# Optimization experiments

Hardware: AMD Instinct MI355X
Metric: run time of the kernel (lower is better)

The kernel has to match this reference:

```python
"""Two-layer hybrid decoder trunk (YOCO-style dual path) over all SEQ positions.

Layer 0 (self-decoder): pre-RMSNorm -> one combined input projection whose columns are
  partitioned into [differential-attention q | k | v | memory-query | SiLU gate].
  Differential attention (6 heads, q1/q2/k1/k2 of 64 dims, values of 128 dims, QK-norm,
  partial rotary on the first 16 dims, learned lambda, per-head sub-RMSNorm) and a 4-head
  cross-attention into 256 memory tokens are concatenated, multiplied by SiLU(gate)
  and sent through one output projection; residual add.
Shared K/V: after the last mixer-A layer the residual stream is RMS-normalised and projected
  once into the stick-breaking keys/values, reused by every mixer-B layer.
Layer 1 (cross-decoder): pre-RMSNorm -> combined projection [stick-breaking q | memory-query |
  SiLU gate]; causal stick-breaking attention (12 heads, strictly causal, log-space cumsum)
  on the shared K/V, memory cross-attention, concatenation, gate, output projection, residual.

Inputs: x (BATCH, SEQ, D_MODEL) f32, mem (BATCH, 256, D_MODEL) f32, positions (BATCH, SEQ) int32,
  plus parameters. Output: (BATCH, SEQ, D_MODEL).
"""
import math
import jax, jax.numpy as jnp
from jax import lax

D_MODEL = 1024
BATCH = 2
SEQ = 8192
DEPTH = 2

HEAD_DIM = 64
N_A_LAYERS = DEPTH // 2
N_B_LAYERS = DEPTH - N_A_LAYERS
MAIN_W = (3 * D_MODEL) // 4
DIFF_HEADS = MAIN_W // (2 * HEAD_DIM)
DIFF_W = DIFF_HEADS * 2 * HEAD_DIM
SB_HEADS = MAIN_W // HEAD_DIM
SB_W = SB_HEADS * HEAD_DIM
MEM_HEADS = 4
MEM_LEN = 256
MEM_W = D_MODEL - MAIN_W
MEM_HEAD_DIM = MEM_W // MEM_HEADS
MIX_W = DIFF_W + MEM_W
A_IN = 3 * DIFF_W + MEM_W + MIX_W
B_IN = SB_W + MEM_W + MIX_W
ROPE_DIM = HEAD_DIM // 4
ROPE_THETA = 500000.0
BLOCK = 128
EPS = 1e-6


def rms_norm(x, g):
    xf = x.astype(jnp.float32)
    y = xf * lax.rsqrt(jnp.mean(xf * xf, axis=-1, keepdims=True) + EPS)
    return (y * g.astype(jnp.float32)).astype(x.dtype)


def rope_cos_sin(positions):
    inv = ROPE_THETA ** (-jnp.arange(0, ROPE_DIM, 2, dtype=jnp.float32) / ROPE_DIM)
    ang = positions.astype(jnp.float32)[..., None] * inv
    return jnp.cos(ang), jnp.sin(ang)


def apply_partial_rope(x, cos, sin):
    half = ROPE_DIM // 2
    c = cos[:, :, None, None, :].astype(x.dtype)
    s = sin[:, :, None, None, :].astype(x.dtype)
    x1 = x[..., :half]
    x2 = x[..., half:ROPE_DIM]
    return jnp.concatenate([x1 * c - x2 * s, x2 * c + x1 * s, x[..., ROPE_DIM:]], axis=-1)


def diff_attention(q, k, v, lam):
    S = q.shape[3]
    scale = HEAD_DIM ** -0.5
    outs = []
    for i in range(S // BLOCK):
        s0, s1 = i * BLOCK, (i + 1) * BLOCK
        sc = jnp.einsum('bchqd,bchkd->bchqk', q[:, :, :, s0:s1], k[:, :, :, :s1]).astype(jnp.float32) * scale
        mask = (s0 + jnp.arange(BLOCK))[:, None] >= jnp.arange(s1)[None, :]
        p = jax.nn.softmax(jnp.where(mask, sc, -jnp.inf), axis=-1)
        w = p[:, 0] - lam * p[:, 1]
        outs.append(jnp.einsum('bhqk,bhkd->bhqd', w.astype(v.dtype), v[:, :, :s1]))
    return jnp.concatenate(outs, axis=2)


def stick_breaking_attention(q, k, v):
    S = q.shape[2]
    scale = HEAD_DIM ** -0.5
    outs = []
    for i in range(S // BLOCK):
        s0, s1 = i * BLOCK, (i + 1) * BLOCK
        z = jnp.einsum('bhqd,bhkd->bhqk', q[:, :, s0:s1], k[:, :, :s1]).astype(jnp.float32) * scale
        mask = (s0 + jnp.arange(BLOCK))[:, None] > jnp.arange(s1)[None, :]
        log_beta = jax.nn.log_sigmoid(z)
        log_1m = jnp.where(mask, jax.nn.log_sigmoid(-z), 0.0)
        suffix = lax.cumsum(log_1m, axis=3, reverse=True) - log_1m
        a = jnp.exp(jnp.where(mask, log_beta + suffix, -jnp.inf))
        outs.append(jnp.einsum('bhqk,bhkd->bhqd', a.astype(v.dtype), v[:, :, :s1]))
    return jnp.concatenate(outs, axis=2)


def memory_attention(qm, mem, l, mem_norm, mem_w_kv, mem_q_norm, mem_k_norm):
    B, S, _ = qm.shape
    M = mem.shape[1]
    kvm = rms_norm(mem, mem_norm[l]) @ mem_w_kv[l]
    km, vm = jnp.split(kvm, 2, axis=-1)
    km = rms_norm(km.reshape(B, M, MEM_HEADS, MEM_HEAD_DIM), mem_k_norm[l])
    vm = vm.reshape(B, M, MEM_HEADS, MEM_HEAD_DIM)
    qh = rms_norm(qm.reshape(B, S, MEM_HEADS, MEM_HEAD_DIM), mem_q_norm[l])
    sc = jnp.einsum('bshd,bmhd->bhsm', qh, km).astype(jnp.float32) * (MEM_HEAD_DIM ** -0.5)
    p = jax.nn.softmax(sc, axis=-1)
    o = jnp.einsum('bhsm,bmhd->bshd', p.astype(vm.dtype), vm)
    return o.reshape(B, S, MEM_W)


def setup_inputs(seed: int = 0) -> dict:
    key = jax.random.key(seed)
    ks = jax.random.split(key, 24)
    nrm = lambda k, shape: jax.random.normal(k, shape, jnp.float32)
    gain = lambda k, shape: 1.0 + 0.02 * nrm(k, shape)
    s_in = D_MODEL ** -0.5
    return {
        "x": nrm(ks[0], (BATCH, SEQ, D_MODEL)),
        "mem": nrm(ks[1], (BATCH, MEM_LEN, D_MODEL)),
        "positions": jnp.broadcast_to(jnp.arange(SEQ, dtype=jnp.int32), (BATCH, SEQ)),
        "a_norm": gain(ks[2], (N_A_LAYERS, D_MODEL)),
        "a_w_in": nrm(ks[3], (N_A_LAYERS, D_MODEL, A_IN)) * s_in,
        "a_q_norm": gain(ks[4], (N_A_LAYERS, HEAD_DIM)),
        "a_k_norm": gain(ks[5], (N_A_LAYERS, HEAD_DIM)),
        "a_lambda_q1": 0.1 * nrm(ks[6], (N_A_LAYERS, HEAD_DIM)),
        "a_lambda_k1": 0.1 * nrm(ks[7], (N_A_LAYERS, HEAD_DIM)),
        "a_lambda_q2": 0.1 * nrm(ks[8], (N_A_LAYERS, HEAD_DIM)),
        "a_lambda_k2": 0.1 * nrm(ks[9], (N_A_LAYERS, HEAD_DIM)),
        "a_subln": gain(ks[10], (N_A_LAYERS, 2 * HEAD_DIM)),
        "a_w_out": nrm(ks[11], (N_A_LAYERS, MIX_W, D_MODEL)) * (MIX_W ** -0.5),
        "kv_norm": gain(ks[12], (D_MODEL,)),
        "w_kv_shared": nrm(ks[13], (D_MODEL, 2 * SB_W)) * s_in,
        "b_norm": gain(ks[14], (N_B_LAYERS, D_MODEL)),
        "b_w_in": nrm(ks[15], (N_B_LAYERS, D_MODEL, B_IN)) * s_in,
        "b_w_out": nrm(ks[16], (N_B_LAYERS, MIX_W, D_MODEL)) * (MIX_W ** -0.5),
        "mem_norm": gain(ks[17], (DEPTH, D_MODEL)),
        "mem_w_kv": nrm(ks[18], (DEPTH, D_MODEL, 2 * MEM_W)) * s_in,
        "mem_q_norm": gain(ks[19], (DEPTH, MEM_HEAD_DIM)),
        "mem_k_norm": gain(ks[20], (DEPTH, MEM_HEAD_DIM)),
    }


def reference(x, mem, positions, a_norm, a_w_in, a_q_norm, a_k_norm, a_lambda_q1, a_lambda_k1,
              a_lambda_q2, a_lambda_k2, a_subln, a_w_out, kv_norm, w_kv_shared, b_norm, b_w_in,
              b_w_out, mem_norm, mem_w_kv, mem_q_norm, mem_k_norm):
    B, S, D = x.shape
    cos, sin = rope_cos_sin(positions)
    k_sb = v_sb = None
    for i in range(DEPTH):
        if i < N_A_LAYERS:
            l = i
            h = rms_norm(x, a_norm[l])
            proj = h @ a_w_in[l]
            q, k, v, qm, gate = jnp.split(
                proj, [DIFF_W, 2 * DIFF_W, 3 * DIFF_W, 3 * DIFF_W + MEM_W], axis=-1)
            q = apply_partial_rope(rms_norm(q.reshape(B, S, 2, DIFF_HEADS, HEAD_DIM), a_q_norm[l]), cos, sin)
            k = apply_partial_rope(rms_norm(k.reshape(B, S, 2, DIFF_HEADS, HEAD_DIM), a_k_norm[l]), cos, sin)
            q = q.transpose(0, 2, 3, 1, 4)
            k = k.transpose(0, 2, 3, 1, 4)
            v = v.reshape(B, S, DIFF_HEADS, 2 * HEAD_DIM).transpose(0, 2, 1, 3)
            lambda_init = 0.8 - 0.6 * math.exp(-0.3 * i)
            lam = (jnp.exp(jnp.sum(a_lambda_q1[l] * a_lambda_k1[l]).astype(jnp.float32))
                   - jnp.exp(jnp.sum(a_lambda_q2[l] * a_lambda_k2[l]).astype(jnp.float32))
                   + lambda_init)
            o = diff_attention(q, k, v, lam).transpose(0, 2, 1, 3)
            o = (rms_norm(o, a_subln[l]) * (1.0 - lambda_init)).reshape(B, S, DIFF_W)
            om = memory_attention(qm, mem, i, mem_norm, mem_w_kv, mem_q_norm, mem_k_norm)
            y = jnp.concatenate([o, om], axis=-1) * jax.nn.silu(gate)
            x = x + y @ a_w_out[l]
        else:
            j = i - N_A_LAYERS
            if i == N_A_LAYERS:
                kv = rms_norm(x, kv_norm) @ w_kv_shared
                k_s, v_s = jnp.split(kv, 2, axis=-1)
                k_sb = k_s.reshape(B, S, SB_HEADS, HEAD_DIM).transpose(0, 2, 1, 3)
                v_sb = v_s.reshape(B, S, SB_HEADS, HEAD_DIM).transpose(0, 2, 1, 3)
            h = rms_norm(x, b_norm[j])
            proj = h @ b_w_in[j]
            q, qm, gate = jnp.split(proj, [SB_W, SB_W + MEM_W], axis=-1)
            q = q.reshape(B, S, SB_HEADS, HEAD_DIM).transpose(0, 2, 1, 3)
            o = stick_breaking_attention(q, k_sb, v_sb).transpose(0, 2, 1, 3).reshape(B, S, SB_W)
            om = memory_attention(qm, mem, i, mem_norm, mem_w_kv, mem_q_norm, mem_k_norm)
            y = jnp.concatenate([o, om], axis=-1) * jax.nn.silu(gate)
            x = x + y @ b_w_out[j]
    return x
```

## Files before the change

kernel.hip:

```cpp
#include <hip/hip_runtime.h>
#include <hip/hip_cooperative_groups.h>
#include <cstdio>
#include <cmath>
#include <cstring>
namespace cg = cooperative_groups;

typedef unsigned short bf16_t;
typedef short bf16x8 __attribute__((ext_vector_type(8)));
typedef short bf16x4 __attribute__((ext_vector_type(4)));
typedef float f32x16 __attribute__((ext_vector_type(16)));
typedef float f32x4 __attribute__((ext_vector_type(4)));
typedef float f32x2 __attribute__((ext_vector_type(2)));
typedef unsigned u32x4 __attribute__((ext_vector_type(4)));
typedef unsigned u32x2 __attribute__((ext_vector_type(2)));
typedef __bf16 bf2_t __attribute__((ext_vector_type(2)));

#define DI __device__ __forceinline__
#define MFMA32(a, b, c) __builtin_amdgcn_mfma_f32_32x32x16_bf16((a), (b), (c), 0, 0, 0)

constexpr int SEQ = 8192, DM = 1024, NTOK = 16384, NP = 3584;
constexpr int NT = 512;
constexpr float EPS = 1e-6f;
constexpr int LDS_ELEMS = 2 * 512 * 72;
constexpr int LDS_BYTES = LDS_ELEMS * 2 + 16;

struct Seg { const float* src; const float* gain; bf16_t* dst; int ld; int col0; int ncols; int pad; };

struct Params {
  const float* x; const float* mem; const int* pos;
  const float* a_q_norm; const float* a_k_norm; const float* lq1; const float* lk1; const float* lq2; const float* lk2; const float* a_subln;
  const float* mem_q_norm; const float* mem_k_norm;
  float* out;
  bf16_t* xb; bf16_t* memb; bf16_t* P; bf16_t* Vt; bf16_t* y;
  bf16_t* Ksb; bf16_t* W1t; bf16_t* W2t; bf16_t* W3t; bf16_t* W4t; bf16_t* Wmt; bf16_t* Km; bf16_t* Vmt;
  float* ssq0; float* ssq1; float* ssqm; float* cs; int* ctr;
  Seg seg[8];
  float inv[8];
};

DI unsigned pk2(float a, float b) { f32x2 v = {a, b}; bf2_t r = __builtin_convertvector(v, bf2_t); return __builtin_bit_cast(unsigned, r); }
DI bf16_t f2bf(float a) { return (bf16_t)(pk2(a, 0.f) & 0xffffu); }
DI float bflo(unsigned w) { return __uint_as_float(w << 16); }
DI float bfhi(unsigned w) { return __uint_as_float(w & 0xffff0000u); }
DI int crow(int reg, int h) { return (reg & 3) + 8 * (reg >> 2) + 4 * h; }
DI int perm16(int kk) { return ((kk >> 2) & 1) * 8 + (kk >> 3) * 4 + (kk & 3); }
DI bf16x8 pack8(const float* v) {
  u32x4 w; w.x = pk2(v[0], v[1]); w.y = pk2(v[2], v[3]); w.z = pk2(v[4], v[5]); w.w = pk2(v[6], v[7]);
  return __builtin_bit_cast(bf16x8, w);
}
DI int opaque_tid() { int t = threadIdx.x; asm volatile("" : "+v"(t)); return t; }
typedef unsigned u32x2v __attribute__((ext_vector_type(2)));
DI float xhalf(float v, int h) {
  const u32x2v rr = __builtin_amdgcn_permlane32_swap(__float_as_uint(v), __float_as_uint(v), false, false);
  return h ? __uint_as_float(rr.x) : __uint_as_float(rr.y);
}
DI f32x16 zero16() { f32x16 z; for (int i = 0; i < 16; ++i) z[i] = 0.f; return z; }

__device__ void phase0(const Params& p, bf16_t* smem) {
  const int tid = opaque_tid(), lane = tid & 63, wid = tid >> 6, nb = gridDim.x, bid = blockIdx.x;
  for (int row0 = (bid * 8 + wid) * 2; row0 < NTOK + 512; row0 += nb * 16) {
    f32x4 v[2][4];
#pragma unroll
    for (int q = 0; q < 2; ++q) {
      const int row = row0 + q;
      const float* src = (row < NTOK) ? p.x + (size_t)row * DM : p.mem + (size_t)(row - NTOK) * DM;
#pragma unroll
      for (int j = 0; j < 4; ++j) v[q][j] = *(const f32x4*)(src + 256 * j + 4 * lane);
    }
#pragma unroll
    for (int q = 0; q < 2; ++q) {
      const int row = row0 + q;
      bf16_t* dst; float* sq;
      if (row < NTOK) { dst = p.xb + (size_t)row * DM; sq = p.ssq0 + (size_t)row * 16; }
      else { const int r2 = row - NTOK; dst = p.memb + (size_t)r2 * DM; sq = p.ssqm + (size_t)r2 * 16; }
#pragma unroll
      for (int j = 0; j < 4; ++j) {
        const f32x4 t = v[q][j];
        float s = t.x * t.x + t.y * t.y + t.z * t.z + t.w * t.w;
        u32x2 w; w.x = pk2(t.x, t.y); w.y = pk2(t.z, t.w);
        *(u32x2*)(dst + 256 * j + 4 * lane) = w;
        s += __shfl_xor(s, 1); s += __shfl_xor(s, 2); s += __shfl_xor(s, 4); s += __shfl_xor(s, 8);
        if ((lane & 15) == 0) sq[4 * j + (lane >> 4)] = s;
      }
    }
  }
  for (int i = bid * NT + tid; i < NTOK * 8; i += nb * NT) {
    const int token = i >> 3, f = i & 7;
    const float ang = (float)p.pos[token] * p.inv[f];
    double rev = (double)ang * 0.15915494309189535;
    rev -= floor(rev);
    const double q4 = rint(rev * 4.0);
    const double a = (rev - q4 * 0.25) * 6.283185307179586;
    const int q = ((int)q4) & 3;
    const double a2 = a * a;
    double sn = -1.0 / 39916800.0; sn = sn * a2 + 1.0 / 362880.0; sn = sn * a2 - 1.0 / 5040.0; sn = sn * a2 + 1.0 / 120.0; sn = sn * a2 - 1.0 / 6.0; sn = sn * a2 + 1.0; sn *= a;
    double cn = 1.0 / 479001600.0; cn = cn * a2 - 1.0 / 3628800.0; cn = cn * a2 + 1.0 / 40320.0; cn = cn * a2 - 1.0 / 720.0; cn = cn * a2 + 1.0 / 24.0; cn = cn * a2 - 0.5; cn = cn * a2 + 1.0;
    double c, s;
    if (q == 0) { c = cn; s = sn; } else if (q == 1) { c = -sn; s = cn; } else if (q == 2) { c = -cn; s = -sn; } else { c = sn; s = -cn; }
    p.cs[(size_t)token * 16 + f] = (float)c;
    p.cs[(size_t)token * 16 + 8 + f] = (float)s;
  }
  {
    f32x4 nv[2]; float ng[2]; bf16_t* ndst = nullptr;
    auto fetch = [&](int t) {
      int ct = t >> 4; const int k0 = (t & 15) * 64;
      int si = 0;
      while (ct >= (p.seg[si].ncols >> 6)) { ct -= (p.seg[si].ncols >> 6); ++si; }
      const Seg sg = p.seg[si];
      const int n0 = ct * 64;
#pragma unroll
      for (int j = 0; j < 2; ++j) {
        const int i = tid + NT * j, kr = i >> 4, c4 = i & 15;
        nv[j] = *(const f32x4*)(sg.src + (size_t)(k0 + kr) * sg.ld + sg.col0 + n0 + c4 * 4);
        ng[j] = sg.gain ? sg.gain[k0 + kr] : 1.f;
      }
      ndst = sg.dst + (size_t)(n0 + (tid >> 3)) * DM + k0 + (tid & 7) * 8;
    };
    if (bid < 2560) fetch(bid);
    for (int t = bid; t < 2560; t += nb) {
      const f32x4 v0 = nv[0], v1 = nv[1]; const float g0 = ng[0], g1 = ng[1]; bf16_t* dst = ndst;
      if (t + nb < 2560) fetch(t + nb);
      __syncthreads();
      {
        const int kr = tid >> 4, c4 = tid & 15;
        smem[(c4 * 4 + 0) * 72 + kr] = f2bf(v0.x * g0); smem[(c4 * 4 + 1) * 72 + kr] = f2bf(v0.y * g0);
        smem[(c4 * 4 + 2) * 72 + kr] = f2bf(v0.z * g0); smem[(c4 * 4 + 3) * 72 + kr] = f2bf(v0.w * g0);
        smem[(c4 * 4 + 0) * 72 + kr + 32] = f2bf(v1.x * g1); smem[(c4 * 4 + 1) * 72 + kr + 32] = f2bf(v1.y * g1);
        smem[(c4 * 4 + 2) * 72 + kr + 32] = f2bf(v1.z * g1); smem[(c4 * 4 + 3) * 72 + kr + 32] = f2bf(v1.w * g1);
      }
      __syncthreads();
      *(u32x4*)dst = *(const u32x4*)(smem + (tid >> 3) * 72 + (tid & 7) * 8);
    }
  }
  __syncthreads();
}

template <int MT>
DI void gemm_core(const bf16_t* __restrict__ Wt, const bf16_t* __restrict__ X, int n0, int m0, f32x16 (&acc)[2][MT], bf16_t* smem) {
  const int tid = opaque_tid(), lane = tid & 63, wid = tid >> 6, wn = wid >> 1, wm = wid & 1, r = lane & 31, h = lane >> 5;
  bf16_t* Ws = smem;
  bf16_t* Xs = smem + 2 * 256 * 72;
  const char* wub = (const char*)(Wt + (size_t)n0 * DM);
  const char* xub = (const char*)(X + (size_t)m0 * DM);
  const unsigned voff = (unsigned)(((tid >> 3) * DM + (tid & 7) * 8) * 2);
#define GLD_W(i, k) (*(const u32x4*)(wub + ((size_t)(i) * 64 * DM * 2 + (size_t)(k) * 128) + voff))
#define GLD_X(i, k) (*(const u32x4*)(xub + ((size_t)(i) * 64 * DM * 2 + (size_t)(k) * 128) + voff))
  const int so = (tid >> 3) * 72 + (tid & 7) * 8;
  u32x4 wr[4], xr[MT];
#pragma unroll
  for (int i = 0; i < 4; ++i) wr[i] = GLD_W(i, 0);
#pragma unroll
  for (int i = 0; i < MT; ++i) xr[i] = GLD_X(i, 0);
  __syncthreads();
#pragma unroll
  for (int i = 0; i < 4; ++i) *(u32x4*)(Ws + so + i * 64 * 72) = wr[i];
#pragma unroll
  for (int i = 0; i < MT; ++i) *(u32x4*)(Xs + so + i * 64 * 72) = xr[i];
#pragma unroll
  for (int i = 0; i < 4; ++i) wr[i] = GLD_W(i, 1);
#pragma unroll
  for (int i = 0; i < MT; ++i) xr[i] = GLD_X(i, 1);
  __syncthreads();
  const int ao = (wn * 64 + r) * 72 + h * 8, bo = (wm * (MT * 32) + r) * 72 + h * 8;
  for (int kt = 0; kt < 16; ++kt) {
    const int cur = (kt & 1) * 256 * 72, nxt = ((kt + 1) & 1) * 256 * 72;
#pragma unroll
    for (int s = 0; s < 4; ++s) {
      bf16x8 a[2], b[MT];
#pragma unroll
      for (int nt = 0; nt < 2; ++nt) a[nt] = *(const bf16x8*)(Ws + cur + ao + nt * 32 * 72 + s * 16);
#pragma unroll
      for (int mt = 0; mt < MT; ++mt) b[mt] = *(const bf16x8*)(Xs + cur + bo + mt * 32 * 72 + s * 16);
      if (kt + 1 < 16) {
        *(u32x4*)(Ws + nxt + so + s * 64 * 72) = wr[s];
        if (s < MT) *(u32x4*)(Xs + nxt + so + s * 64 * 72) = xr[s < MT ? s : 0];
        if (kt + 2 < 16) {
          wr[s] = GLD_W(s, kt + 2);
          if (s < MT) xr[s < MT ? s : 0] = GLD_X(s, kt + 2);
        }
      }
#pragma unroll
      for (int nt = 0; nt < 2; ++nt)
#pragma unroll
        for (int mt = 0; mt < MT; ++mt) acc[nt][mt] = MFMA32(a[nt], b[mt], acc[nt][mt]);
    }
    __syncthreads();
  }
}

DI float row_rinv(const float* ssq, int token) {
  const f32x4* q = (const f32x4*)(ssq + (size_t)token * 16);
  const f32x4 a = q[0], b = q[1], c = q[2], d = q[3];
  const float s = ((a.x + a.y) + (a.z + a.w)) + ((b.x + b.y) + (b.z + b.w)) + ((c.x + c.y) + (c.z + c.w)) + ((d.x + d.y) + (d.z + d.w));
  return rsqrtf(s * (1.f / 1024.f) + EPS);
}

enum { EK_QKROPE = 0, EK_NORM = 1, EK_PLAIN = 2, EK_VT = 3, EK_SILU = 4, EK_VBLK = 5 };

template <int MT>
DI void epi_proj(const f32x16 (&acc)[2][MT], int kind, const float* __restrict__ ssq0, const float* __restrict__ gain, const float* __restrict__ cs0,
                 bf16_t* __restrict__ dbase, int ld, bf16_t* __restrict__ vbase, int vt_ld, bf16_t* smem, float qscale) {
  const int tid = opaque_tid(), lane = tid & 63, wid = tid >> 6, r = lane & 31, h = lane >> 5;
  bf16_t* wreg = smem + wid * 9216;
#pragma unroll
  for (int mt = 0; mt < MT; ++mt) {
    const float rs = row_rinv(ssq0, mt * 32);
    float v[2][16];
#pragma unroll
// ... 229 lines not shown
  u32x4 kr[2], vr[2];
#pragma unroll
  for (int i = 0; i < 2; ++i) { kr[i] = GLD_K(i, 0); vr[i] = GLD_V(i, 0); }
#pragma unroll
  for (int i = 0; i < 2; ++i) {
    *(u32x4*)(smem + kso + i * 64 * 72) = kr[i];
    *(u32x4*)(smem + vso + i * 64 * 72) = vr[i];
  }
#pragma unroll
  for (int i = 0; i < 2; ++i) { kr[i] = GLD_K(i, 1); vr[i] = GLD_V(i, 1); }
  __syncthreads();
  for (int kt = 0; kt < nkt; ++kt) {
    const int cur = (kt & 1) * SSTR, nxt = ((kt + 1) & 1) * SSTR;
    if (kt + 1 < nkt) {
#pragma unroll
      for (int i = 0; i < 2; ++i) {
        *(u32x4*)(smem + nxt + kso + i * 64 * 72) = kr[i];
        *(u32x4*)(smem + nxt + vso + i * 64 * 72) = vr[i];
      }
      if (kt + 2 < nkt) {
#pragma unroll
        for (int i = 0; i < 2; ++i) { kr[i] = GLD_K(i, kt + 2); vr[i] = GLD_V(i, kt + 2); }
      }
    }
    const int k0 = kt * 64;
    if (k0 <= q0 + 31) {
      bf16x8 kfr[8], vfa[8], vfb[8];
#pragma unroll
      for (int s = 0; s < 8; ++s) kfr[s] = *(const bf16x8*)(smem + cur + kro + (s >> 2) * 32 * 72 + (s & 3) * 16);
      __builtin_amdgcn_sched_barrier(0);
      f32x16 S0 = zero16(), S1 = zero16();
#pragma unroll
      for (int s = 0; s < 4; ++s) S0 = MFMA32(kfr[s], qf[s], S0);
#pragma unroll
      for (int s = 0; s < 8; ++s) vfa[s] = *(const bf16x8*)(smem + cur + vro + (s >> 1) * 32 * 72 + (s & 1) * 16);
#pragma unroll
      for (int s = 0; s < 4; ++s) S1 = MFMA32(kfr[4 + s], qf[s], S1);
      __builtin_amdgcn_sched_barrier(0);
      const int dq = q0 + r - k0 - 4 * h;
      float pv[16]; bf16x8 pk[2];
#pragma unroll
      for (int s = 0; s < 8; ++s) vfb[s] = *(const bf16x8*)(smem + cur + vro + (s >> 1) * 32 * 72 + 32 + (s & 1) * 16);
#pragma unroll
      for (int i = 0; i < 16; ++i) pv[i] = __builtin_amdgcn_exp2f(S0[i]);
      if (k0 + 31 > q0) {
#pragma unroll
        for (int i = 0; i < 16; ++i) if ((i & 3) + 8 * (i >> 2) > dq) pv[i] = 0.f;
      }
#pragma unroll
      for (int i = 0; i < 16; ++i) l += pv[i];
      pk[0] = pack8(pv); pk[1] = pack8(pv + 8);
      __builtin_amdgcn_sched_barrier(0);
#pragma unroll
      for (int s = 0; s < 8; ++s) O[s >> 1] = MFMA32(vfa[s], pk[s & 1], O[s >> 1]);
#pragma unroll
      for (int i = 0; i < 16; ++i) pv[i] = __builtin_amdgcn_exp2f(S1[i]);
      if (k0 + 63 > q0) {
#pragma unroll
        for (int i = 0; i < 16; ++i) if (32 + (i & 3) + 8 * (i >> 2) > dq) pv[i] = 0.f;
      }
#pragma unroll
      for (int i = 0; i < 16; ++i) l += pv[i];
      bf16x8 pq[2]; pq[0] = pack8(pv); pq[1] = pack8(pv + 8);
      __builtin_amdgcn_sched_barrier(0);
#pragma unroll
      for (int s = 0; s < 8; ++s) O[s >> 1] = MFMA32(vfb[s], pq[s & 1], O[s >> 1]);
    }
    __syncthreads();
  }
  l += __shfl_xor(l, 32);
  float* xch = (float*)smem + (size_t)wq * 65 * 64 + lane;
  if (grp == 1) {
#pragma unroll
    for (int dvt = 0; dvt < 4; ++dvt)
#pragma unroll
      for (int i = 0; i < 16; ++i) xch[(dvt * 16 + i) * 64] = O[dvt][i];
    xch[64 * 64] = l;
  }
  __syncthreads();
  if (grp == 0) {
    const float i1 = 1.f / l, i2 = lam / xch[64 * 64];
    float ss = 0.f;
#pragma unroll
    for (int dvt = 0; dvt < 4; ++dvt)
#pragma unroll
      for (int i = 0; i < 16; ++i) { const float o = O[dvt][i] * i1 - xch[(dvt * 16 + i) * 64] * i2; O[dvt][i] = o; ss += o * o; }
    ss += __shfl_xor(ss, 32);
    const float rn = rsqrtf(ss * (1.f / 128.f) + EPS) * 0.8f;
#pragma unroll
    for (int dvt = 0; dvt < 4; ++dvt)
#pragma unroll
      for (int i = 0; i < 16; ++i) O[dvt][i] *= rn;
    const size_t tok0 = (size_t)b * SEQ + q0;
    store_gated<4>(O, (float*)smem + 16640 + wq * 4352, p.P + tok0 * NP + 2560 + hd * 128, p.y + tok0 * DM + hd * 128, p.a_subln, lane);
  }
}

__device__ void mem_wave(const Params& p, int l, int b, int mh, int q0, float sc2, float msh, bf16_t* smem) {
  const int tid = opaque_tid(), lane = tid & 63, r = lane & 31, h = lane >> 5;
  const size_t tok = (size_t)b * SEQ + q0 + r;
  const bf16_t* prow = p.P + tok * NP;
  bf16x8 qf[4];
#pragma unroll
  for (int s = 0; s < 4; ++s) qf[s] = *(const bf16x8*)(prow + 2304 + mh * 64 + s * 16 + h * 8);
  const bf16_t* Kl = p.Km + ((size_t)(l * 2 + b) * 256 + r) * 256 + mh * 64 + h * 8;
  const bf16_t* Vl = p.Vmt + ((size_t)(l * 2 + b) * 256 + mh * 64 + r) * 256 + 8 * h;
  f32x16 O[2]; O[0] = zero16(); O[1] = zero16();
  float lsum = 0.f;
  bf16x8 kf[4], vf[4], kn[4], vn[4];
#pragma unroll
  for (int s = 0; s < 4; ++s) { kf[s] = *(const bf16x8*)(Kl + s * 16); vf[s] = *(const bf16x8*)(Vl + (s >> 1) * 32 * 256 + (s & 1) * 16); }
#pragma unroll
  for (int s = 0; s < 4; ++s) { kn[s] = kf[s]; vn[s] = vf[s]; }
  for (int kt = 0; kt < 8; ++kt) {
    if (kt + 1 < 8) {
      const int k1 = (kt + 1) * 32;
#pragma unroll
      for (int s = 0; s < 4; ++s) { kn[s] = *(const bf16x8*)(Kl + (size_t)k1 * 256 + s * 16); vn[s] = *(const bf16x8*)(Vl + (s >> 1) * 32 * 256 + k1 + (s & 1) * 16); }
    }
    __builtin_amdgcn_sched_barrier(0);
    f32x16 S = zero16();
#pragma unroll
    for (int s = 0; s < 4; ++s) S = MFMA32(kf[s], qf[s], S);
    float pv[16];
#pragma unroll
    for (int i = 0; i < 16; ++i) { pv[i] = __builtin_amdgcn_exp2f(S[i] * sc2 - msh); lsum += pv[i]; }
    bf16x8 pk[2]; pk[0] = pack8(pv); pk[1] = pack8(pv + 8);
#pragma unroll
    for (int s = 0; s < 4; ++s) O[s >> 1] = MFMA32(vf[s], pk[s & 1], O[s >> 1]);
#pragma unroll
    for (int s = 0; s < 4; ++s) { kf[s] = kn[s]; vf[s] = vn[s]; }
  }
  lsum += __shfl_xor(lsum, 32);
  const float inv = __builtin_amdgcn_rcpf(lsum);
#pragma unroll
  for (int dvt = 0; dvt < 2; ++dvt)
#pragma unroll
    for (int i = 0; i < 16; ++i) O[dvt][i] *= inv;
  store_gated<2>(O, (float*)smem + (tid >> 6) * 4608, prow - (size_t)r * NP + 2560 + 768 + mh * 64, p.y + (tok - r) * DM + 768 + mh * 64, nullptr, lane);
}

__device__ void sb_wave(const Params& p, int b, int hd, int q0, bf16_t* smem) {
  const int tid = opaque_tid(), lane = tid & 63, r = lane & 31, h = lane >> 5;
  const bf16_t* Pb = p.P + (size_t)b * SEQ * NP;
  const bf16_t* Kl = p.Ksb + (((size_t)b * 12 + hd) * SEQ + r) * 64 + h * 8;
  const bf16_t* Vl = p.Vt + ((size_t)b * 12 + hd) * 256 * 2048 + r * 32 + 8 * h;
  const size_t tok = (size_t)b * SEQ + q0 + r;
  bf16x8 qf[4];
#pragma unroll
  for (int s = 0; s < 4; ++s) qf[s] = *(const bf16x8*)(Pb + (size_t)(q0 + r) * NP + hd * 64 + s * 16 + h * 8);
  f32x16 O[2]; O[0] = zero16(); O[1] = zero16();
  float R = 0.f;
  const int ktd = q0 >> 5;
  bf16x8 kf[4], kn[4], vf[4], vn[4];
#pragma unroll
  for (int s = 0; s < 4; ++s) {
    kf[s] = *(const bf16x8*)(Kl + (size_t)q0 * 64 + s * 16); kn[s] = kf[s];
    vf[s] = *(const bf16x8*)(Vl + (size_t)ktd * 2048 + (s >> 1) * 32 * 32 + (s & 1) * 16); vn[s] = vf[s];
  }
  for (int kt = ktd; kt >= 0; --kt) {
    const int k0 = kt * 32;
    const bool diag = (kt == ktd);
    if (kt > 0) {
#pragma unroll
      for (int s = 0; s < 4; ++s) {
        kn[s] = *(const bf16x8*)(Kl + (size_t)(k0 - 32) * 64 + s * 16);
        vn[s] = *(const bf16x8*)(Vl + (size_t)(kt - 1) * 2048 + (s >> 1) * 32 * 32 + (s & 1) * 16);
      }
    }
    __builtin_amdgcn_sched_barrier(0);
    f32x16 S = zero16();
#pragma unroll
    for (int s = 0; s < 4; ++s) S = MFMA32(kf[s], qf[s], S);
    float lb[16], f[16];
#pragma unroll
    for (int i = 0; i < 16; ++i) {
      const float z = S[i];
      const float L = __builtin_amdgcn_logf(1.f + __builtin_amdgcn_exp2f(-fabsf(z)));
      const float lbv = fminf(z, 0.f) - L;
      lb[i] = lbv; f[i] = lbv - z;
    }
    if (diag) {
#pragma unroll
      for (int i = 0; i < 16; ++i) if (crow(i, h) >= r) f[i] = 0.f;
    }
    float T[4], PT[4], loc[16];
#pragma unroll
    for (int g = 0; g < 4; ++g) {
      loc[4 * g + 3] = 0.f;
      loc[4 * g + 2] = f[4 * g + 3];
      loc[4 * g + 1] = loc[4 * g + 2] + f[4 * g + 2];
      loc[4 * g + 0] = loc[4 * g + 1] + f[4 * g + 1];
      T[g] = loc[4 * g + 0] + f[4 * g + 0];
    }
#pragma unroll
    for (int g = 0; g < 4; ++g) PT[g] = xhalf(T[g], h);
    float hg = R;
    float av[16];
#pragma unroll
    for (int g = 3; g >= 0; --g) {
      const float base = hg + (h == 0 ? PT[g] : 0.f);
#pragma unroll
      for (int i = 0; i < 4; ++i) av[4 * g + i] = __builtin_amdgcn_exp2f(lb[4 * g + i] + (base + loc[4 * g + i]));
      hg += T[g] + PT[g];
    }
    if (diag) {
#pragma unroll
      for (int i = 0; i < 16; ++i) if (crow(i, h) >= r) av[i] = 0.f;
    }
    R = hg;
    bf16x8 pk[2]; pk[0] = pack8(av); pk[1] = pack8(av + 8);
#pragma unroll
    for (int s = 0; s < 4; ++s) O[s >> 1] = MFMA32(vf[s], pk[s & 1], O[s >> 1]);
#pragma unroll
    for (int s = 0; s < 4; ++s) { kf[s] = kn[s]; vf[s] = vn[s]; }
    if (__all(R < -104.f * 1.4426950408889634f)) break;
  }
  store_gated<2>(O, (float*)smem + (tid >> 6) * 4608, p.P + (tok - r) * NP + 2560 + hd * 64, p.y + (tok - r) * DM + hd * 64, nullptr, lane);
}

DI float wave_sum(float v) { for (int o = 32; o > 0; o >>= 1) v += __shfl_xor(v, o); return v; }
DI float wave_max(float v) { for (int o = 32; o > 0; o >>= 1) v = fmaxf(v, __shfl_xor(v, o)); return v; }

DI bool gemm_sched(int rd, int ntn, int& mti, int& nti) {
  const int nb = gridDim.x, bid = blockIdx.x;
  if (nb == 256) {
    const int xcd = bid & 7, li = bid >> 3, ti = rd * 32 + li;
    if (ti >= 8 * ntn) return false;
    mti = xcd * 8 + (ti & 7); nti = ti >> 3; return true;
  }
  const int t = rd * nb + bid;
  if (t >= 64 * ntn) return false;
  mti = t / ntn; nti = t % ntn; return true;
}

DI void proj_phase(const Params& p, int layer, bf16_t* smem) {
  const int nb = gridDim.x, bid = blockIdx.x;
  if (nb == 256) {
    const int xcd = bid & 7, li = bid >> 3;
    for (int rd = 0; rd < 3; ++rd) { const int ti = rd * 32 + li; proj_tile<4>(p, layer, (xcd * 8 + (ti & 7)) * 256, ti >> 3, smem); }
    { const int ti = 96 + (li >> 1); proj_tile<2>(p, layer, (xcd * 8 + (ti & 7)) * 256 + (li & 1) * 128, ti >> 3, smem); }
  } else {
    for (int t = bid; t < 64 * 14; t += nb) proj_tile<4>(p, layer, (t / 14) * 256, t % 14, smem);
  }
}

DI void grid_barrier(unsigned* bar, unsigned& target) {
  asm volatile("s_waitcnt vmcnt(0)" ::: "memory");
  __syncthreads();
  if (threadIdx.x == 0) {
    __builtin_amdgcn_fence(__ATOMIC_RELEASE, "agent");
    asm volatile("s_waitcnt vmcnt(0)" ::: "memory");
    (void)__hip_atomic_fetch_add(bar, 1u, __ATOMIC_RELAXED, __HIP_MEMORY_SCOPE_AGENT);
    target += gridDim.x;
    while ((int)(__hip_atomic_load(bar, __ATOMIC_RELAXED, __HIP_MEMORY_SCOPE_AGENT) - target) < 0) __builtin_amdgcn_s_sleep(1);
    __builtin_amdgcn_fence(__ATOMIC_ACQUIRE, "agent");
    asm volatile("s_waitcnt vmcnt(0)" ::: "memory");
  }
  __syncthreads();
}

__global__ void __launch_bounds__(512, 2) yoco_fwd(Params p) {
  extern __shared__ __attribute__((aligned(16))) bf16_t smem[];
  cg::grid_group grid = cg::this_grid();
  const int tid = threadIdx.x, lane = tid & 63, wid = tid >> 6, nb = gridDim.x, bid = blockIdx.x, grp = wid >> 2, wq = wid & 3;
  int* s_unit = (int*)(smem + LDS_ELEMS);
  const float LOG2E = 1.4426950408889634f;
  unsigned* bar = (unsigned*)(p.ctr + 64);
  unsigned btarget = 0;
  if (tid == 0) btarget = __hip_atomic_load(bar + 64, __ATOMIC_RELAXED, __HIP_MEMORY_SCOPE_AGENT);
  if (bid == 0 && tid < 64) p.ctr[tid] = 0;
  if (p.out == nullptr) grid.sync();

  phase0(p, smem);
  grid_barrier(bar, btarget);

  proj_phase(p, 0, smem);
  grid_barrier(bar, btarget);

  {
    const float d1 = wave_sum(p.lq1[lane] * p.lk1[lane]), d2 = wave_sum(p.lq2[lane] * p.lk2[lane]);
    const float lam = __expf(d1) - __expf(d2) + 0.2f;
    const float mqa = wave_max(fabsf(p.a_q_norm[lane])), mka = wave_max(fabsf(p.a_k_norm[lane]));
    const float mqm = wave_max(fabsf(p.mem_q_norm[lane])), mkm = wave_max(fabsf(p.mem_k_norm[lane]));
    const float sc2 = 0.125f * LOG2E;
    const float msh_a = 8.f * mqa * mka * LOG2E, msh_m = 8.f * mqm * mkm * LOG2E;
    unsigned* kvflag = (unsigned*)(p.ctr + 16);
    bool memkv_ready = false;
    const int xq = bid & 7;
    for (;;) {
      __syncthreads();
      if (tid == 0) *s_unit = atomicAdd(&p.ctr[40 + xq], 1);
      __syncthreads();
      const int u = *s_unit;
      if (u >= 1 + 96 + 32) break;
      if (u == 0) {
        mem_tile(p, xq >> 2, (xq >> 1) & 1, xq & 1, smem);
        if (xq < 4) {
          asm volatile("s_waitcnt vmcnt(0)" ::: "memory");
          __syncthreads();
          if (tid == 0) {
            __builtin_amdgcn_fence(__ATOMIC_RELEASE, "agent");
            asm volatile("s_waitcnt vmcnt(0)" ::: "memory");
            (void)__hip_atomic_fetch_add(kvflag, 1u, __ATOMIC_RELAXED, __HIP_MEMORY_SCOPE_AGENT);
          }
        }
      } else if (u < 1 + 96) {
        const int a = u - 1;
        int bh, qb;
        if (a < 32) { bh = 8 + (xq >> 1); qb = 62 + (xq & 1) - 2 * a; } else { bh = xq; qb = 63 - (a - 32); }
        attn_a_unit(p, bh / 6, bh % 6, qb, smem, lam, msh_a);
      } else {
        if (!memkv_ready) {
          if (tid == 0) {
            while (__hip_atomic_load(kvflag, __ATOMIC_RELAXED, __HIP_MEMORY_SCOPE_AGENT) < 4u) __builtin_amdgcn_s_sleep(1);
            __builtin_amdgcn_fence(__ATOMIC_ACQUIRE, "agent");
            asm volatile("s_waitcnt vmcnt(0)" ::: "memory");
          }
          __syncthreads();
          memkv_ready = true;
        }
        const int v = (xq * 32 + (u - 97)) * 2 + grp; mem_wave(p, 0, v >> 8, v & 3, ((v & 255) >> 2) * 128 + wq * 32, sc2, msh_m, smem);
      }
    }
  }
  grid_barrier(bar, btarget);

  {
    int mti, nti;
    for (int rd = 0; gemm_sched(rd, 4, mti, nti); ++rd) out_tile(p, p.W2t, true, mti, nti, smem);
  }
  grid_barrier(bar, btarget);

  proj_phase(p, 1, smem);
  grid_barrier(bar, btarget);

  {
    const float mqm = wave_max(fabsf(p.mem_q_norm[64 + lane])), mkm = wave_max(fabsf(p.mem_k_norm[64 + lane]));
    const float sc2 = 0.125f * LOG2E, msh_m = 8.f * mqm * mkm * LOG2E;
    for (int u = bid + nb * wid; u < 6144 + 2048; u += nb * 8) {
      if (u < 6144) { const int qb = 63 - u / 96, rem = u % 96, bh = rem >> 2; sb_wave(p, bh / 12, bh % 12, qb * 128 + (rem & 3) * 32, smem); }
      else { const int v = u - 6144, rem = v & 1023; mem_wave(p, 1, v >> 10, (rem >> 2) & 3, (rem >> 4) * 128 + (rem & 3) * 32, sc2, msh_m, smem); }
    }
  }
  grid_barrier(bar, btarget);
  if (bid == 0 && tid == 0) __hip_atomic_store(bar + 64, btarget, __ATOMIC_RELAXED, __HIP_MEMORY_SCOPE_AGENT);

  {
    int mti, nti;
    for (int rd = 0; gemm_sched(rd, 4, mti, nti); ++rd) out_tile(p, p.W4t, false, mti, nti, smem);
  }
}

extern "C" void kernel_launch(void* const* d_in, const int* in_sizes, int n_in, void* d_out, int out_size, void* d_ws, size_t ws_size, hipStream_t stream) {
  static int grid_blocks = 0;
  if (!grid_blocks) {
    int dev = 0, cus = 0, per_cu = 0;
    (void)hipGetDevice(&dev);
    (void)hipDeviceGetAttribute(&cus, hipDeviceAttributeMultiprocessorCount, dev);
    (void)hipFuncSetAttribute((const void*)yoco_fwd, hipFuncAttributeMaxDynamicSharedMemorySize, LDS_BYTES);
    (void)hipOccupancyMaxActiveBlocksPerMultiprocessor(&per_cu, yoco_fwd, NT, LDS_BYTES);
    if (per_cu > 1) per_cu = 1;
    if (per_cu < 1) per_cu = 1;
    grid_blocks = cus * per_cu;
  }
  Params p;
  memset(&p, 0, sizeof(p));
  const float* const* in = (const float* const*)d_in;
  p.x = in[0]; p.mem = in[1]; p.pos = (const int*)d_in[2];
  p.a_q_norm = in[5]; p.a_k_norm = in[6]; p.lq1 = in[7]; p.lk1 = in[8]; p.lq2 = in[9]; p.lk2 = in[10]; p.a_subln = in[11];
  p.mem_q_norm = in[20]; p.mem_k_norm = in[21];
  p.out = (float*)d_out;
  char* w = (char*)d_ws;
  size_t off = 0;
  auto take = [&](size_t bytes) { char* q = w + off; off += (bytes + 255) & ~(size_t)255; return q; };
  p.ctr = (int*)take(1024);
  p.P = (bf16_t*)take((size_t)NTOK * NP * 2);
  p.Vt = (bf16_t*)take((size_t)2 * 768 * SEQ * 2);
  p.xb = (bf16_t*)take((size_t)NTOK * DM * 2);
  p.y = (bf16_t*)take((size_t)NTOK * DM * 2);
  p.Ksb = (bf16_t*)take((size_t)2 * 768 * SEQ * 2);
  p.W1t = (bf16_t*)take((size_t)3584 * DM * 2);
  p.W2t = (bf16_t*)take((size_t)1024 * DM * 2);
  p.W3t = (bf16_t*)take((size_t)3584 * DM * 2);
  p.W4t = (bf16_t*)take((size_t)1024 * DM * 2);
  p.Wmt = (bf16_t*)take((size_t)2 * 512 * DM * 2);
  p.memb = (bf16_t*)take((size_t)512 * DM * 2);
  p.Km = (bf16_t*)take((size_t)2 * 512 * 256 * 2);
  p.Vmt = (bf16_t*)take((size_t)2 * 512 * 256 * 2);
  p.ssq0 = (float*)take((size_t)NTOK * 16 * 4);
  p.ssq1 = (float*)take((size_t)NTOK * 16 * 4);
  p.ssqm = (float*)take((size_t)512 * 16 * 4);
  p.cs = (float*)take((size_t)NTOK * 16 * 4);
  const float* a_norm = in[3]; const float* a_w_in = in[4]; const float* a_w_out = in[12]; const float* kv_norm = in[13]; const float* w_kv = in[14];
  const float* b_norm = in[15]; const float* b_w_in = in[16]; const float* b_w_out = in[17]; const float* mem_norm = in[18]; const float* mem_w_kv = in[19];
  auto setseg = [&](int i, const float* src, const float* gain, bf16_t* dst, int ld, int col0, int ncols) {
    p.seg[i].src = src; p.seg[i].gain = gain; p.seg[i].dst = dst; p.seg[i].ld = ld; p.seg[i].col0 = col0; p.seg[i].ncols = ncols; p.seg[i].pad = 0; };
  setseg(0, a_w_in, a_norm, p.W1t, 3584, 0, 3584);
  setseg(1, a_w_out, nullptr, p.W2t, 1024, 0, 1024);
  setseg(2, b_w_in, b_norm, p.W3t, 2048, 0, 768);
  setseg(3, w_kv, kv_norm, p.W3t + (size_t)768 * DM, 1536, 0, 1536);
  setseg(4, b_w_in, b_norm, p.W3t + (size_t)2304 * DM, 2048, 768, 1280);
  setseg(5, b_w_out, nullptr, p.W4t, 1024, 0, 1024);
  setseg(6, mem_w_kv, mem_norm, p.Wmt, 512, 0, 512);
  setseg(7, mem_w_kv + (size_t)1024 * 512, mem_norm + 1024, p.Wmt + (size_t)512 * DM, 512, 0, 512);
  for (int i = 0; i < 8; ++i) p.inv[i] = (float)pow(500000.0, -(double)i / 8.0);
  void* args[] = {&p};
  hipError_t e = hipLaunchCooperativeKernel((const void*)yoco_fwd, dim3(grid_blocks), dim3(NT), args, LDS_BYTES, stream);
  if (e != hipSuccess) fprintf(stderr, "cooperative launch failed: %s (grid %d)\n", hipGetErrorString(e), grid_blocks);
}
```

Baseline: 957.1 us.

## Use hierarchical per-XCD grid barrier and simplify stick-breaking V prefetch

Replaces the flat single-counter grid barrier with a two-level barrier: blocks first arrive on a per-XCD counter, and only the last arriver of each XCD touches a global counter and waits for the global generation. Blocks count their own XCD population at first use by reading the hardware XCC id. The aim is to cut contention on one atomic across the whole device. The stick-breaking loop also loads V for the current tile inside the loop instead of double-buffering it, which lowers register pressure but exposes load latency. The permlane32 swap is replaced by a shfl_xor. The new barrier adds persistent state across calls and bounded spin loops that could misbehave if counts go out of sync.

```diff
diff --git a/kernel.hip b/kernel.hip
--- a/kernel.hip
+++ b/kernel.hip
@@ -33,7 +33,7 @@
   float* out;
   bf16_t* xb; bf16_t* memb; bf16_t* P; bf16_t* Vt; bf16_t* y;
   bf16_t* Ksb; bf16_t* W1t; bf16_t* W2t; bf16_t* W3t; bf16_t* W4t; bf16_t* Wmt; bf16_t* Km; bf16_t* Vmt;
-  float* ssq0; float* ssq1; float* ssqm; float* cs; int* ctr;
+  float* ssq0; float* ssq1; float* ssqm; float* cs; int* ctr; unsigned* xbw;
   Seg seg[8];
   float inv[8];
 };
@@ -49,11 +49,6 @@
   return __builtin_bit_cast(bf16x8, w);
 }
 DI int opaque_tid() { int t = threadIdx.x; asm volatile("" : "+v"(t)); return t; }
-typedef unsigned u32x2v __attribute__((ext_vector_type(2)));
-DI float xhalf(float v, int h) {
-  const u32x2v rr = __builtin_amdgcn_permlane32_swap(__float_as_uint(v), __float_as_uint(v), false, false);
-  return h ? __uint_as_float(rr.x) : __uint_as_float(rr.y);
-}
 DI f32x16 zero16() { f32x16 z; for (int i = 0; i < 16; ++i) z[i] = 0.f; return z; }
 
 __device__ void phase0(const Params& p, bf16_t* smem) {
@@ -589,21 +584,17 @@
   f32x16 O[2]; O[0] = zero16(); O[1] = zero16();
   float R = 0.f;
   const int ktd = q0 >> 5;
-  bf16x8 kf[4], kn[4], vf[4], vn[4];
-#pragma unroll
-  for (int s = 0; s < 4; ++s) {
-    kf[s] = *(const bf16x8*)(Kl + (size_t)q0 * 64 + s * 16); kn[s] = kf[s];
-    vf[s] = *(const bf16x8*)(Vl + (size_t)ktd * 2048 + (s >> 1) * 32 * 32 + (s & 1) * 16); vn[s] = vf[s];
-  }
+  bf16x8 kf[4], kn[4], vf[4];
+#pragma unroll
+  for (int s = 0; s < 4; ++s) { kf[s] = *(const bf16x8*)(Kl + (size_t)q0 * 64 + s * 16); kn[s] = kf[s]; }
   for (int kt = ktd; kt >= 0; --kt) {
     const int k0 = kt * 32;
     const bool diag = (kt == ktd);
+#pragma unroll
+    for (int s = 0; s < 4; ++s) vf[s] = *(const bf16x8*)(Vl + (size_t)kt * 2048 + (s >> 1) * 32 * 32 + (s & 1) * 16);
     if (kt > 0) {
 #pragma unroll
-      for (int s = 0; s < 4; ++s) {
-        kn[s] = *(const bf16x8*)(Kl + (size_t)(k0 - 32) * 64 + s * 16);
-        vn[s] = *(const bf16x8*)(Vl + (size_t)(kt - 1) * 2048 + (s >> 1) * 32 * 32 + (s & 1) * 16);
-      }
+      for (int s = 0; s < 4; ++s) kn[s] = *(const bf16x8*)(Kl + (size_t)(k0 - 32) * 64 + s * 16);
     }
     __builtin_amdgcn_sched_barrier(0);
     f32x16 S = zero16();
@@ -631,7 +622,7 @@
       T[g] = loc[4 * g + 0] + f[4 * g + 0];
     }
 #pragma unroll
-    for (int g = 0; g < 4; ++g) PT[g] = xhalf(T[g], h);
+    for (int g = 0; g < 4; ++g) PT[g] = __shfl_xor(T[g], 32);
     float hg = R;
     float av[16];
 #pragma unroll
@@ -650,7 +641,7 @@
 #pragma unroll
     for (int s = 0; s < 4; ++s) O[s >> 1] = MFMA32(vf[s], pk[s & 1], O[s >> 1]);
 #pragma unroll
-    for (int s = 0; s < 4; ++s) { kf[s] = kn[s]; vf[s] = vn[s]; }
+    for (int s = 0; s < 4; ++s) kf[s] = kn[s];
     if (__all(R < -104.f * 1.4426950408889634f)) break;
   }
   store_gated<2>(O, (float*)smem + (tid >> 6) * 4608, p.P + (tok - r) * NP + 2560 + hd * 64, p.y + (tok - r) * DM + hd * 64, nullptr, lane);
@@ -682,15 +673,49 @@
   }
 }
 
-DI void grid_barrier(unsigned* bar, unsigned& target) {
+DI unsigned xb_ld(unsigned* q) { return __hip_atomic_load(q, __ATOMIC_RELAXED, __HIP_MEMORY_SCOPE_AGENT); }
+DI unsigned xb_add(unsigned* q, unsigned v) { return __hip_atomic_fetch_add(q, v, __ATOMIC_RELAXED, __HIP_MEMORY_SCOPE_AGENT); }
+DI void xb_st(unsigned* q, unsigned v) { __hip_atomic_store(q, v, __ATOMIC_RELAXED, __HIP_MEMORY_SCOPE_AGENT); }
+struct XB { unsigned* w; unsigned x, nx, nxcc, bsub, bgen, btop, btg, k; };
+#define XB_SPIN(cond) do { unsigned sp_ = 0; while (cond) { __builtin_amdgcn_s_sleep(1); if (++sp_ > (1u << 21)) break; } } while (0)
+DI void xb_init(XB& b, unsigned* w) {
+  b.w = w; b.k = 0; b.nx = 0; b.nxcc = 0;
+  b.x = (unsigned)__builtin_amdgcn_s_getreg((3 << 11) | 20) & 0xFu;
+  b.bsub = xb_ld(w + 4096 + 1024 + 64 * b.x); b.bgen = xb_ld(w + 4096 + 2048 + 64 * b.x);
+  b.btop = xb_ld(w + 4096 + 3072); b.btg = xb_ld(w + 4096 + 3136);
+  (void)xb_add(w + 64 * b.x, 1u);
+}
+DI void grid_barrier(XB& b, bool last) {
   asm volatile("s_waitcnt vmcnt(0)" ::: "memory");
   __syncthreads();
   if (threadIdx.x == 0) {
-    __builtin_amdgcn_fence(__ATOMIC_RELEASE, "agent");
-    asm volatile("s_waitcnt vmcnt(0)" ::: "memory");
-    (void)__hip_atomic_fetch_add(bar, 1u, __ATOMIC_RELAXED, __HIP_MEMORY_SCOPE_AGENT);
-    target += gridDim.x;
-    while ((int)(__hip_atomic_load(bar, __ATOMIC_RELAXED, __HIP_MEMORY_SCOPE_AGENT) - target) < 0) __builtin_amdgcn_s_sleep(1);
+    unsigned* w = b.w;
+    if (b.k == 0) {
+      unsigned tot = 0, nx = 0, nxcc = 0, sp = 0;
+      for (;;) {
+        tot = 0; nx = 0; nxcc = 0;
+        for (unsigned j = 0; j < 16; ++j) { const unsigned c = xb_ld(w + 64 * j) - xb_ld(w + 4096 + 64 * j); tot += c; nxcc += (c != 0u); if (j == b.x) nx = c; }
+        if (tot == gridDim.x || ++sp > (1u << 18)) break;
+        __builtin_amdgcn_s_sleep(1);
+      }
+      b.nx = nx; b.nxcc = nxcc;
+    }
+    b.k += 1;
+    const unsigned old = xb_add(w + 1024 + 64 * b.x, 1u);
+    if (old - b.bsub + 1u == b.k * b.nx) {
+      __builtin_amdgcn_fence(__ATOMIC_RELEASE, "agent");
+      asm volatile("s_waitcnt vmcnt(0)" ::: "memory");
+      const unsigned ot = xb_add(w + 3072, 1u);
+      if (ot - b.btop + 1u == b.k * b.nxcc) {
+        if (last) { xb_st(w + 4096 + 3072, b.btop + b.k * b.nxcc); xb_st(w + 4096 + 3136, b.btg + b.k); }
+        (void)xb_add(w + 3136, 1u);
+      }
+      XB_SPIN((int)(xb_ld(w + 3136) - b.btg - b.k) < 0);
+      if (last) { xb_st(w + 4096 + 64 * b.x, xb_ld(w + 64 * b.x)); xb_st(w + 4096 + 1024 + 64 * b.x, b.bsub + b.k * b.nx); xb_st(w + 4096 + 2048 + 64 * b.x, b.bgen + b.k); }
+      (void)xb_add(w + 2048 + 64 * b.x, 1u);
+    } else {
+      XB_SPIN((int)(xb_ld(w + 2048 + 64 * b.x) - b.bgen - b.k) < 0);
+    }
     __builtin_amdgcn_fence(__ATOMIC_ACQUIRE, "agent");
     asm volatile("s_waitcnt vmcnt(0)" ::: "memory");
   }
@@ -703,17 +728,16 @@
   const int tid = threadIdx.x, lane = tid & 63, wid = tid >> 6, nb = gridDim.x, bid = blockIdx.x, grp = wid >> 2, wq = wid & 3;
   int* s_unit = (int*)(smem + LDS_ELEMS);
   const float LOG2E = 1.4426950408889634f;
-  unsigned* bar = (unsigned*)(p.ctr + 64);
-  unsigned btarget = 0;
-  if (tid == 0) btarget = __hip_atomic_load(bar + 64, __ATOMIC_RELAXED, __HIP_MEMORY_SCOPE_AGENT);
+  XB xb = {};
+  if (tid == 0) xb_init(xb, p.xbw);
   if (bid == 0 && tid < 64) p.ctr[tid] = 0;
   if (p.out == nullptr) grid.sync();
 
   phase0(p, smem);
-  grid_barrier(bar, btarget);
+  grid_barrier(xb, false);
 
   proj_phase(p, 0, smem);
-  grid_barrier(bar, btarget);
+  grid_barrier(xb, false);
 
   {
     const float d1 = wave_sum(p.lq1[lane] * p.lk1[lane]), d2 = wave_sum(p.lq2[lane] * p.lk2[lane]);
@@ -761,16 +785,16 @@
       }
     }
   }
-  grid_barrier(bar, btarget);
+  grid_barrier(xb, false);
 
   {
     int mti, nti;
     for (int rd = 0; gemm_sched(rd, 4, mti, nti); ++rd) out_tile(p, p.W2t, true, mti, nti, smem);
   }
-  grid_barrier(bar, btarget);
+  grid_barrier(xb, false);
 
   proj_phase(p, 1, smem);
-  grid_barrier(bar, btarget);
+  grid_barrier(xb, false);
 
   {
     const float mqm = wave_max(fabsf(p.mem_q_norm[64 + lane])), mkm = wave_max(fabsf(p.mem_k_norm[64 + lane]));
@@ -780,8 +804,7 @@
       else { const int v = u - 6144, rem = v & 1023; mem_wave(p, 1, v >> 10, (rem >> 2) & 3, (rem >> 4) * 128 + (rem & 3) * 32, sc2, msh_m, smem); }
     }
   }
-  grid_barrier(bar, btarget);
-  if (bid == 0 && tid == 0) __hip_atomic_store(bar + 64, btarget, __ATOMIC_RELAXED, __HIP_MEMORY_SCOPE_AGENT);
+  grid_barrier(xb, true);
 
   {
     int mti, nti;
@@ -812,6 +835,7 @@
   size_t off = 0;
   auto take = [&](size_t bytes) { char* q = w + off; off += (bytes + 255) & ~(size_t)255; return q; };
   p.ctr = (int*)take(1024);
+  p.xbw = (unsigned*)take(32768);
   p.P = (bf16_t*)take((size_t)NTOK * NP * 2);
   p.Vt = (bf16_t*)take((size_t)2 * 768 * SEQ * 2);
   p.xb = (bf16_t*)take((size_t)NTOK * DM * 2);
```

Result: faster. 869.7 us (-9.1%).
